# Kernel optimization log

Hardware: AMD Instinct MI355X
Metric: run time of the kernel (lower is better)

## Reference

```python
"""Hybrid bidirectional encoder layer: parallel differential-attention and bidirectional HGRN2 branches
merged by per-channel sigmoid gates, followed by a squared-ReLU MLP, with sandwich RMSNorm.

Inputs:  x_prompt (BATCH, SEQ, D_MODEL), x_sample (DEC_BATCH, DEC_SEQ, D_MODEL), shared weights.
Outputs: (y_prompt (BATCH, SEQ, D_MODEL), y_sample (DEC_BATCH, DEC_SEQ, D_MODEL)).
"""
import math
import jax, jax.numpy as jnp
from jax import lax
import numpy as np

D_MODEL = 1024
BATCH = 4
SEQ = 4096
DEPTH = 1
DEC_BATCH = 8
DEC_SEQ = 8192

A_HEADS = 8
A_HEAD_DIM = 64
A_VALUE_DIM = 2 * A_HEAD_DIM
A_QK = A_HEADS * 2 * A_HEAD_DIM
A_WIDTH = A_HEADS * A_VALUE_DIM
Q_BLOCK = 128
NUM_BUCKETS = 32
MAX_DISTANCE = 128
G_HEADS = 8
G_KEY_DIM = 128
G_VALUE_DIM = 128
G_KWIDTH = G_HEADS * G_KEY_DIM
G_VWIDTH = G_HEADS * G_VALUE_DIM
CHUNK = 64
D_FF = 4 * D_MODEL
EPS = 1e-6

IN_SPLITS = (A_QK, A_QK, A_WIDTH, G_KWIDTH, G_KWIDTH, G_KWIDTH, G_VWIDTH, G_VWIDTH, D_MODEL, D_MODEL)
IN_WIDTH = sum(IN_SPLITS)
SPLIT_IDX = tuple(int(s) for s in np.cumsum(IN_SPLITS)[:-1])


def rmsnorm(x, g):
    xf = x.astype(jnp.float32)
    y = xf * lax.rsqrt(jnp.mean(xf * xf, axis=-1, keepdims=True) + EPS)
    return (y * g.astype(jnp.float32)).astype(x.dtype)


def t5_bucket(rel):
    nb = NUM_BUCKETS // 2
    ret = (rel > 0).astype(jnp.int32) * nb
    n = jnp.abs(rel)
    max_exact = nb // 2
    is_small = n < max_exact
    nf = jnp.maximum(n, 1).astype(jnp.float32)
    large = max_exact + (jnp.log(nf / max_exact) / math.log(MAX_DISTANCE / max_exact)
                         * (nb - max_exact)).astype(jnp.int32)
    large = jnp.minimum(large, nb - 1)
    return ret + jnp.where(is_small, n, large)


def diff_attention(q, k, v, rel_bias, lam, lam_init, g_sub):
    B, T = q.shape[0], q.shape[1]
    nblk = T // Q_BLOCK
    scale = A_HEAD_DIM ** -0.5
    kpos = jnp.arange(T, dtype=jnp.int32)
    qb = q.reshape(B, nblk, Q_BLOCK, A_HEADS, 2, A_HEAD_DIM).transpose(1, 0, 2, 3, 4, 5)
    starts = jnp.arange(nblk, dtype=jnp.int32) * Q_BLOCK

    def block(args):
        qblk, start = args
        s = jnp.einsum('bqhcd,bkhcd->bhcqk', qblk, k).astype(jnp.float32) * scale
        qpos = start + jnp.arange(Q_BLOCK, dtype=jnp.int32)
        bucket = t5_bucket(kpos[None, :] - qpos[:, None])
        bias = jnp.transpose(rel_bias[bucket].astype(jnp.float32), (2, 0, 1))
        p = jax.nn.softmax(s + bias[None, :, None], axis=-1)
        w = p[:, :, 0] - lam * p[:, :, 1]
        return jnp.einsum('bhqk,bkhv->bqhv', w.astype(v.dtype), v)

    o = lax.map(block, (qb, starts))
    o = o.transpose(1, 0, 2, 3, 4).reshape(B, T, A_HEADS, A_VALUE_DIM)
    o = rmsnorm(o, g_sub) * (1.0 - lam_init)
    return o.reshape(B, T, A_WIDTH)


def gla_chunk_scan(q, k, v, g):
    B, H, T, dk = q.shape
    dv = v.shape[-1]
    n = T // CHUNK

    def chunks(a):
        return jnp.moveaxis(a.reshape(B, H, n, CHUNK, a.shape[-1]), 2, 0)

    mask = jnp.tril(jnp.ones((CHUNK, CHUNK), dtype=bool))[..., None]

    def step(S, inp):
        qc, kc, vc, gc = inp
        b = jnp.cumsum(gc, axis=-2)
        diff = b[..., :, None, :] - b[..., None, :, :]
        decay = jnp.where(mask, jnp.exp(jnp.where(mask, diff, 0.0)), 0.0)
        A = jnp.einsum('bhtk,bhsk,bhtsk->bhts', qc, kc, decay)
        o = (jnp.einsum('bhtk,bhkv->bhtv', qc * jnp.exp(b), S)
             + jnp.einsum('bhts,bhsv->bhtv', A, vc))
        bl = b[..., -1:, :]
        S = (jnp.exp(bl)[..., 0, :, None] * S
             + jnp.einsum('bhsk,bhsv->bhkv', kc * jnp.exp(bl - b), vc))
        return S, o

    S0 = jnp.zeros((B, H, dk, dv), jnp.float32)
    _, o = lax.scan(step, S0, (chunks(q), chunks(k), chunks(v), chunks(g)))
    return jnp.moveaxis(o, 0, 2).reshape(B, H, T, dv)


def hgrn2_bidir(q, zf_fwd, zf_bwd, i, og, lb_f, lb_b, g_out):
    B, T = q.shape[0], q.shape[1]

    def heads(a, d):
        return a.astype(jnp.float32).reshape(B, T, G_HEADS, d).transpose(0, 2, 1, 3)

    qh = heads(q, G_KEY_DIM)
    vh = heads(i, G_VALUE_DIM)

    def direction(zf, lb, flip):
        f = lb + (1.0 - lb) * jax.nn.sigmoid(zf.astype(jnp.float32))
        kh = heads(1.0 - f, G_KEY_DIM)
        gh = heads(jnp.log(f), G_KEY_DIM)
        if flip:
            o = gla_chunk_scan(jnp.flip(qh, 2), jnp.flip(kh, 2), jnp.flip(vh, 2), jnp.flip(gh, 2))
            return jnp.flip(o, 2)
        return gla_chunk_scan(qh, kh, vh, gh)

    o = direction(zf_fwd, lb_f, False) + direction(zf_bwd, lb_b, True)
    o = o.transpose(0, 2, 1, 3)
    gate = jax.nn.silu(og.astype(jnp.float32)).reshape(B, T, G_HEADS, G_VALUE_DIM)
    o = rmsnorm(o, g_out) * gate
    return o.reshape(B, T, G_VWIDTH).astype(q.dtype)


def encoder_layer(x, l, rel_bias, g_mix_pre, w_in, lam_q1, lam_k1, lam_q2, lam_k2, g_attn_sub,
                  lb_fwd, lb_bwd, g_hgrn_out, w_proj_a, w_proj_b, w_out, g_mix_post,
                  g_mlp_pre, w_mlp_up, w_mlp_down, g_mlp_post):
    B, T = x.shape[0], x.shape[1]
    h = rmsnorm(x, g_mix_pre[l])
    proj = h @ w_in[l]
    aq, ak, av, gq, gff, gfb, gi, gog, ga, gb = jnp.split(proj, SPLIT_IDX, axis=-1)

    lam_init = 0.8 - 0.6 * math.exp(-0.3 * l)
    lam = (jnp.exp(jnp.sum(lam_q1[l].astype(jnp.float32) * lam_k1[l].astype(jnp.float32)))
           - jnp.exp(jnp.sum(lam_q2[l].astype(jnp.float32) * lam_k2[l].astype(jnp.float32)))
           + lam_init)
    o_a = diff_attention(aq.reshape(B, T, A_HEADS, 2, A_HEAD_DIM),
                         ak.reshape(B, T, A_HEADS, 2, A_HEAD_DIM),
                         av.reshape(B, T, A_HEADS, A_VALUE_DIM),
                         rel_bias, lam, lam_init, g_attn_sub[l])

    lb_f = jnp.cumsum(jax.nn.softmax(lb_fwd.astype(jnp.float32), axis=0), axis=0)[l]
    lb_b = jnp.cumsum(jax.nn.softmax(lb_bwd.astype(jnp.float32), axis=0), axis=0)[l]
    o_b = hgrn2_bidir(gq, gff, gfb, gi, gog, lb_f, lb_b, g_hgrn_out[l])

    merged = jax.nn.sigmoid(ga) * (o_a @ w_proj_a[l]) + jax.nn.sigmoid(gb) * (o_b @ w_proj_b[l])
    x = x + rmsnorm(merged @ w_out[l], g_mix_post[l])

    h = rmsnorm(x, g_mlp_pre[l])
    u = jnp.square(jax.nn.relu(h @ w_mlp_up[l]))
    return x + rmsnorm(u @ w_mlp_down[l], g_mlp_post[l])


def setup_inputs(seed: int = 0) -> dict:
    key = jax.random.key(seed)
    ks = jax.random.split(key, 24)
    nrm = jax.random.normal

    def gain(k, d):
        return 1.0 + 0.05 * nrm(k, (DEPTH, d), jnp.float32)

    return {
        'x_prompt': nrm(ks[0], (BATCH, SEQ, D_MODEL), jnp.float32),
        'x_sample': nrm(ks[1], (DEC_BATCH, DEC_SEQ, D_MODEL), jnp.float32),
        'rel_bias': 0.5 * nrm(ks[2], (NUM_BUCKETS, A_HEADS), jnp.float32),
        'g_mix_pre': gain(ks[3], D_MODEL),
        'w_in': nrm(ks[4], (DEPTH, D_MODEL, IN_WIDTH), jnp.float32) * D_MODEL ** -0.5,
        'lam_q1': 0.1 * nrm(ks[5], (DEPTH, A_HEAD_DIM), jnp.float32),
        'lam_k1': 0.1 * nrm(ks[6], (DEPTH, A_HEAD_DIM), jnp.float32),
        'lam_q2': 0.1 * nrm(ks[7], (DEPTH, A_HEAD_DIM), jnp.float32),
        'lam_k2': 0.1 * nrm(ks[8], (DEPTH, A_HEAD_DIM), jnp.float32),
        'g_attn_sub': gain(ks[9], A_VALUE_DIM),
        'lb_fwd': 0.5 * nrm(ks[10], (DEPTH + 1, G_KWIDTH), jnp.float32),
        'lb_bwd': 0.5 * nrm(ks[11], (DEPTH + 1, G_KWIDTH), jnp.float32),
        'g_hgrn_out': gain(ks[12], G_VALUE_DIM),
        'w_proj_a': nrm(ks[13], (DEPTH, A_WIDTH, D_MODEL), jnp.float32) * A_WIDTH ** -0.5,
        'w_proj_b': nrm(ks[14], (DEPTH, G_VWIDTH, D_MODEL), jnp.float32) * G_VWIDTH ** -0.5,
        'w_out': nrm(ks[15], (DEPTH, D_MODEL, D_MODEL), jnp.float32) * D_MODEL ** -0.5,
        'g_mix_post': gain(ks[16], D_MODEL),
        'g_mlp_pre': gain(ks[17], D_MODEL),
        'w_mlp_up': nrm(ks[18], (DEPTH, D_MODEL, D_FF), jnp.float32) * D_MODEL ** -0.5,
        'w_mlp_down': nrm(ks[19], (DEPTH, D_FF, D_MODEL), jnp.float32) * D_FF ** -0.5,
        'g_mlp_post': gain(ks[20], D_MODEL),
    }


def reference(x_prompt, x_sample, rel_bias, g_mix_pre, w_in, lam_q1, lam_k1, lam_q2, lam_k2,
              g_attn_sub, lb_fwd, lb_bwd, g_hgrn_out, w_proj_a, w_proj_b, w_out, g_mix_post,
              g_mlp_pre, w_mlp_up, w_mlp_down, g_mlp_post):
    def trunk(x):
        for l in range(DEPTH):
            x = encoder_layer(x, l, rel_bias, g_mix_pre, w_in, lam_q1, lam_k1, lam_q2, lam_k2,
                              g_attn_sub, lb_fwd, lb_bwd, g_hgrn_out, w_proj_a, w_proj_b, w_out,
                              g_mix_post, g_mlp_pre, w_mlp_up, w_mlp_down, g_mlp_post)
        return x

    y_prompt = trunk(x_prompt)
    y_sample = trunk(x_sample)
    return (y_prompt, y_sample)
```

## Files before the change

### kernel.hip

```cpp
#include <hip/hip_runtime.h>
#include <hip/hip_cooperative_groups.h>
#include <cstdio>
#include <cstdint>
namespace cg = cooperative_groups;

#ifndef N_LAUNCH_MODE
#define N_LAUNCH_MODE 1
#endif

#define LAS __attribute__((address_space(3)))
typedef unsigned short bf16_t;
typedef short bf16x8 __attribute__((ext_vector_type(8)));
typedef float f32x4 __attribute__((ext_vector_type(4)));
typedef float f32x16 __attribute__((ext_vector_type(16)));
typedef unsigned u32x4 __attribute__((ext_vector_type(4)));
typedef unsigned u32x2 __attribute__((ext_vector_type(2)));
typedef float f32x2_t __attribute__((ext_vector_type(2)));
typedef __bf16 bf16x2_t __attribute__((ext_vector_type(2)));

constexpr int D = 1024, NPROJ = 10240, FF = 4096;
constexpr int MR = 16384;
constexpr int NROUND = 5;
constexpr float EPS = 1e-6f;
constexpr float LOG2E = 1.4426950408889634f;
// ... 211 lines not shown

constexpr int LDS_BYTES = 151552;

__device__ __forceinline__ float wave_sum(float v) {
#pragma unroll
    for (int o = 1; o < 64; o <<= 1) v += __shfl_xor(v, o);
    return v;
}
__device__ __forceinline__ float half_sum(float v) {
#pragma unroll
    for (int o = 1; o < 32; o <<= 1) v += __shfl_xor(v, o);
    return v;
}

__device__ __forceinline__ void p0_transpose_item(const float* W, int K, int N, bf16_t* WT, LAS float* scr, int item, int lane, bool scale_q) {
    const int nblk = N / 32, kb = item / nblk, nb = item % nblk, k0 = 64 * kb, n0 = 32 * nb;
    const float sc = (scale_q && n0 < 1024) ? QSCALE : 1.f;
#pragma unroll 8
    for (int i = 0; i < 32; ++i) { const int kk = 2 * i + (lane >> 5); scr[kk * 33 + (lane & 31)] = W[(size_t)(k0 + kk) * N + n0 + (lane & 31)] * sc; }
    asm volatile("s_waitcnt lgkmcnt(0)" ::: "memory");
    const int c = lane & 7;
#pragma unroll
    for (int j = 0; j < 4; ++j) { const int n = (lane >> 3) + 8 * j; const LAS float* s = scr + (8 * c) * 33 + n;
        u32x4 o; o.x = cvtpk(s[0 * 33], s[1 * 33]); o.y = cvtpk(s[2 * 33], s[3 * 33]); o.z = cvtpk(s[4 * 33], s[5 * 33]); o.w = cvtpk(s[6 * 33], s[7 * 33]);
        *(u32x4*)(WT + (size_t)(n0 + n) * K + k0 + 8 * c) = o; }
    asm volatile("s_waitcnt lgkmcnt(0)" ::: "memory");
}

__device__ __forceinline__ void row_prenorm(const float* xrow, const float* g, bf16_t* orow, int lane) {
    f32x4 v[4]; float s = 0.f;
#pragma unroll
    for (int j = 0; j < 4; ++j) { v[j] = *(const f32x4*)(xrow + 4 * lane + 256 * j); s += (v[j].x * v[j].x + v[j].y * v[j].y) + (v[j].z * v[j].z + v[j].w * v[j].w); }
    const float r = 1.f / sqrtf(wave_sum(s) * (1.f / D) + EPS);
#pragma unroll
    for (int j = 0; j < 4; ++j) { const f32x4 gg = *(const f32x4*)(g + 4 * lane + 256 * j);
        u32x2 w; w.x = cvtpk(v[j].x * r * gg.x, v[j].y * r * gg.y); w.y = cvtpk(v[j].z * r * gg.z, v[j].w * r * gg.w);
        *(u32x2*)(orow + 4 * lane + 256 * j) = w; }
}
__device__ __forceinline__ void row_normres1(const float* xrow, const bf16_t* yrow, const float* g1, const float* g2, float* outrow, bf16_t* hrow, int lane) {
    f32x4 y[4]; float s = 0.f;
#pragma unroll
    for (int j = 0; j < 4; ++j) { const u32x2 w = *(const u32x2*)(yrow + 4 * lane + 256 * j);
        y[j] = (f32x4){bf2f(w.x & 0xffffu), bf2f(w.x >> 16), bf2f(w.y & 0xffffu), bf2f(w.y >> 16)};
        s += (y[j].x * y[j].x + y[j].y * y[j].y) + (y[j].z * y[j].z + y[j].w * y[j].w); }
    const float r = 1.f / sqrtf(wave_sum(s) * (1.f / D) + EPS);
    float s2 = 0.f;
#pragma unroll
    for (int j = 0; j < 4; ++j) { const f32x4 xx = *(const f32x4*)(xrow + 4 * lane + 256 * j); const f32x4 gg = *(const f32x4*)(g1 + 4 * lane + 256 * j);
        y[j] = xx + y[j] * r * gg; *(f32x4*)(outrow + 4 * lane + 256 * j) = y[j];
        s2 += (y[j].x * y[j].x + y[j].y * y[j].y) + (y[j].z * y[j].z + y[j].w * y[j].w); }
    const float r2 = 1.f / sqrtf(wave_sum(s2) * (1.f / D) + EPS);
#pragma unroll
    for (int j = 0; j < 4; ++j) { const f32x4 gg = *(const f32x4*)(g2 + 4 * lane + 256 * j);
        u32x2 w; w.x = cvtpk(y[j].x * r2 * gg.x, y[j].y * r2 * gg.y); w.y = cvtpk(y[j].z * r2 * gg.z, y[j].w * r2 * gg.w);
        *(u32x2*)(hrow + 4 * lane + 256 * j) = w; }
}
__device__ __forceinline__ void row_final(const bf16_t* yrow, const float* g, float* outrow, int lane) {
    f32x4 y[4]; float s = 0.f;
#pragma unroll
    for (int j = 0; j < 4; ++j) { const u32x2 w = *(const u32x2*)(yrow + 4 * lane + 256 * j);
        y[j] = (f32x4){bf2f(w.x & 0xffffu), bf2f(w.x >> 16), bf2f(w.y & 0xffffu), bf2f(w.y >> 16)};
        s += (y[j].x * y[j].x + y[j].y * y[j].y) + (y[j].z * y[j].z + y[j].w * y[j].w); }
    const float r = 1.f / sqrtf(wave_sum(s) * (1.f / D) + EPS);
#pragma unroll
    for (int j = 0; j < 4; ++j) { const f32x4 xx = *(const f32x4*)(outrow + 4 * lane + 256 * j); const f32x4 gg = *(const f32x4*)(g + 4 * lane + 256 * j);
        *(f32x4*)(outrow + 4 * lane + 256 * j) = xx + y[j] * r * gg; }
}
__device__ __forceinline__ void row_hgrn_fin(const float* of, const float* ob, const bf16_t* ogrow, const float* gout, bf16_t* orow, int lane) {
#pragma unroll
    for (int j = 0; j < 4; ++j) {
        const int col = 4 * lane + 256 * j;
        f32x4 v = *(const f32x4*)(of + col) + *(const f32x4*)(ob + col);
        const float ss = half_sum((v.x * v.x + v.y * v.y) + (v.z * v.z + v.w * v.w));
        const float r = 1.f / sqrtf(ss * (1.f / 128.f) + EPS);
        const f32x4 gg = *(const f32x4*)(gout + (col & 127));
        const u32x2 w = *(const u32x2*)(ogrow + col);
        const float g0 = bf2f(w.x & 0xffffu), g1 = bf2f(w.x >> 16), g2 = bf2f(w.y & 0xffffu), g3 = bf2f(w.y >> 16);
        u32x2 o; o.x = cvtpk(v.x * r * gg.x * g0 * sigmoidf_(g0), v.y * r * gg.y * g1 * sigmoidf_(g1));
        o.y = cvtpk(v.z * r * gg.z * g2 * sigmoidf_(g2), v.w * r * gg.w * g3 * sigmoidf_(g3));
        *(u32x2*)(orow + col) = o;
    }
}

constexpr int AT_K0 = 0, AT_V0 = 16384, AT_TAB = 49152;
__device__ __forceinline__ int t5_bucket_dev(int rel) {
    const int n = rel < 0 ? -rel : rel; const int ret = rel > 0 ? 16 : 0;
    int b;
    if (n < 8) b = n; else if (n < 12) b = 8; else if (n < 16) b = 9; else if (n < 23) b = 10; else if (n < 32) b = 11; else if (n < 46) b = 12; else if (n < 64) b = 13; else if (n < 91) b = 14; else b = 15;
    return ret + b;
}
__device__ __forceinline__ void attn_item(LAS unsigned char* lds, const bf16_t* proj, const bf16_t* vT, bf16_t* oa, float* stash, const float* relb, const float* gsub, float lam,
                                          int s, int h, int qb, int T) {
    int tid_ = threadIdx.x; asm volatile("" : "+v"(tid_));
    const int tid = tid_, lane = tid & 63, r32 = lane & 31, hi = lane >> 5; const int wid = __builtin_amdgcn_readfirstlane(tid >> 6);
    const int NT = T / 64;
    const size_t rowbase = (size_t)s * T;
    LAS float* tab = (LAS float*)(lds + AT_TAB);
    __syncthreads();
    for (int i = tid; i < 257; i += 512) tab[i] = relb[t5_bucket_dev(i - 128) * 8 + h] * LOG2E;
    const float cL = relb[15 * 8 + h] * LOG2E, cR = relb[31 * 8 + h] * LOG2E;
    const int qlo = qb * 256 + wid * 32;
    const size_t qrow = rowbase + qlo + r32;
    const int kkey = tid >> 3, kch = tid & 7;
    const unsigned kdst = (kch >> 1) * 2048 + (kch & 1) * 1024 + (kkey >> 5) * 512 + (kkey & 31) * 16;
    unsigned vdst[2]; const bf16_t* vsrc[2];
#pragma unroll
    for (int i = 0; i < 2; ++i) { const int idx = tid + 512 * i, dv = idx >> 3, ch = idx & 7;
        vdst[i] = ((dv >> 5) * 4 + (ch >> 1)) * 1024 + (ch & 1) * 512 + (dv & 31) * 16;
        vsrc[i] = vT + ((size_t)(s * 8 + h) * 128 + dv) * T + ch * 8; }
    float* st = stash + ((size_t)blockIdx.x * 512 + tid) * 64;
#pragma unroll 1
    for (int c = 0; c < 2; ++c) {
        bf16x8 qr[4];
#pragma unroll
        for (int d0 = 0; d0 < 4; ++d0) qr[d0] = *(const bf16x8*)(proj + qrow * NPROJ + C_AQ + h * 128 + c * 64 + 16 * d0 + 8 * hi);
        const bf16_t* ksrc = proj + (rowbase + kkey) * NPROJ + C_AK + h * 128 + c * 64 + kch * 8;
        f32x16 o[4];
#pragma unroll
        for (int i = 0; i < 4; ++i)
#pragma unroll
            for (int r = 0; r < 16; ++r) o[i][r] = 0.f;
        float l = 0.f;
        __syncthreads();
        {
            const u32x4 kreg = *(const u32x4*)(ksrc);
            const u32x4 v0 = *(const u32x4*)(vsrc[0]), v1 = *(const u32x4*)(vsrc[1]);
            *(LAS u32x4*)(lds + AT_K0 + kdst) = kreg; *(LAS u32x4*)(lds + AT_V0 + vdst[0]) = v0; *(LAS u32x4*)(lds + AT_V0 + vdst[1]) = v1;
        }
        __syncthreads();
#pragma unroll 1
        for (int kt = 0; kt < NT; ++kt) {
            const int cur = kt & 1; const bool more = (kt + 1 < NT);
            u32x4 kreg, v0, v1;
            if (more) { kreg = *(const u32x4*)(ksrc + (size_t)(kt + 1) * 64 * NPROJ); v0 = *(const u32x4*)(vsrc[0] + (kt + 1) * 64); v1 = *(const u32x4*)(vsrc[1] + (kt + 1) * 64); }
            const LAS unsigned char* Kb = lds + AT_K0 + cur * 8192; const LAS unsigned char* Vb = lds + AT_V0 + cur * 16384;
            f32x16 p0, p1;
#pragma unroll
            for (int r = 0; r < 16; ++r) { p0[r] = 0.f; p1[r] = 0.f; }
#pragma unroll
            for (int d0 = 0; d0 < 4; ++d0) {
                const bf16x8 a0 = *(const LAS bf16x8*)(Kb + d0 * 2048 + hi * 1024 + r32 * 16);
                const bf16x8 a1 = *(const LAS bf16x8*)(Kb + d0 * 2048 + hi * 1024 + 512 + r32 * 16);
                p0 = __builtin_amdgcn_mfma_f32_32x32x16_bf16(a0, qr[d0], p0, 0, 0, 0);
                p1 = __builtin_amdgcn_mfma_f32_32x32x16_bf16(a1, qr[d0], p1, 0, 0, 0);
            }
            __builtin_amdgcn_sched_barrier(0);
            const int k0 = kt * 64;
            if (k0 - (qlo + 31) >= 128) {
#pragma unroll
                for (int r = 0; r < 16; ++r) { p0[r] = fexp2(p0[r] + cR); p1[r] = fexp2(p1[r] + cR); }
            } else if (k0 + 63 - qlo <= -128) {
#pragma unroll
                for (int r = 0; r < 16; ++r) { p0[r] = fexp2(p0[r] + cL); p1[r] = fexp2(p1[r] + cL); }
            } else {
                const int qpos = qlo + r32;
#pragma unroll
                for (int r = 0; r < 16; ++r) {
                    const int rel0 = k0 + crow(r, hi) - qpos, rel1 = rel0 + 32;
                    const int i0 = min(max(rel0, -128), 128) + 128, i1 = min(max(rel1, -128), 128) + 128;
                    p0[r] = fexp2(p0[r] + tab[i0]); p1[r] = fexp2(p1[r] + tab[i1]);
                }
            }
            float sa = 0.f, sb = 0.f;
#pragma unroll
            for (int r = 0; r < 16; ++r) { sa += p0[r]; sb += p1[r]; }
            l += sa + sb;
            u32x4 pw[4];
#pragma unroll
            for (int i = 0; i < 4; ++i) { pw[0][i] = cvtpk(p0[2 * i], p0[2 * i + 1]); pw[1][i] = cvtpk(p0[8 + 2 * i], p0[8 + 2 * i + 1]);
                                          pw[2][i] = cvtpk(p1[2 * i], p1[2 * i + 1]); pw[3][i] = cvtpk(p1[8 + 2 * i], p1[8 + 2 * i + 1]); }
            __builtin_amdgcn_sched_barrier(0);
#pragma unroll
            for (int ks = 0; ks < 4; ++ks) {
#pragma unroll
                for (int dvb = 0; dvb < 4; ++dvb) {
                    const bf16x8 vf = *(const LAS bf16x8*)(Vb + (dvb * 4 + ks) * 1024 + hi * 512 + r32 * 16);
                    o[dvb] = __builtin_amdgcn_mfma_f32_32x32x16_bf16(vf, __builtin_bit_cast(bf16x8, pw[ks]), o[dvb], 0, 0, 0);
                }
                __builtin_amdgcn_sched_barrier(0);
            }
            if (more) { const int nx = cur ^ 1;
                *(LAS u32x4*)(lds + AT_K0 + nx * 8192 + kdst) = kreg; *(LAS u32x4*)(lds + AT_V0 + nx * 16384 + vdst[0]) = v0; *(LAS u32x4*)(lds + AT_V0 + nx * 16384 + vdst[1]) = v1; }
            __syncthreads();
        }
        l += __shfl_xor(l, 32);
        const float rl = 1.f / l;
        if (c == 0) {
#pragma unroll
            for (int i = 0; i < 4; ++i)
#pragma unroll
                for (int g = 0; g < 4; ++g) *(f32x4*)(st + i * 16 + 4 * g) = (f32x4){o[i][4 * g] * rl, o[i][4 * g + 1] * rl, o[i][4 * g + 2] * rl, o[i][4 * g + 3] * rl};
        } else {
            float ss = 0.f;
#pragma unroll
            for (int i = 0; i < 4; ++i)
#pragma unroll
                for (int g = 0; g < 4; ++g) { const f32x4 s0 = *(const f32x4*)(st + i * 16 + 4 * g);
#pragma unroll
                    for (int j = 0; j < 4; ++j) { const float v = s0[j] - lam * (o[i][4 * g + j] * rl); o[i][4 * g + j] = v; ss += v * v; } }
            ss += __shfl_xor(ss, 32);
            const float rn = 0.8f / sqrtf(ss * (1.f / 128.f) + EPS);
            bf16_t* orow = oa + qrow * D + h * 128;
#pragma unroll
            for (int i = 0; i < 4; ++i)
#pragma unroll
                for (int g = 0; g < 4; ++g) { const int dv = 32 * i + 8 * g + 4 * hi; const f32x4 gg = *(const f32x4*)(gsub + dv);
                    u32x2 w; w.x = cvtpk(o[i][4 * g] * rn * gg.x, o[i][4 * g + 1] * rn * gg.y); w.y = cvtpk(o[i][4 * g + 2] * rn * gg.z, o[i][4 * g + 3] * rn * gg.w);
                    *(u32x2*)(orow + dv) = w; }
        }
    }
}

constexpr int HG_QT = 0, HG_KT = 17408, HG_QH = 34816, HG_VT = 52224, HG_DIR = 70656;
constexpr int HG_HS = 2 * HG_DIR;
static_assert(HG_HS + 2048 <= LDS_BYTES, "HGRN LDS map");
struct HgIds { int tid, lane, r32, hi, wid, d, k, half, wq; };
__device__ __forceinline__ HgIds hg_ids() {
    int tid_ = threadIdx.x; asm volatile("" : "+v"(tid_));
    HgIds I; I.tid = tid_; I.lane = tid_ & 63; I.r32 = I.lane & 31; I.hi = I.lane >> 5; I.wid = __builtin_amdgcn_readfirstlane(tid_ >> 6);
    I.d = tid_ >> 8; I.k = tid_ & 127; I.half = (tid_ >> 7) & 1; I.wq = I.wid & 3; return I;
}
__device__ __forceinline__ void hgrn_a_item(LAS unsigned char* lds, const bf16_t* proj, bf16_t* SB, float* DEC, const float* lbfw, const float* lbbw, int s, int h, int c, int T) {
    const HgIds I = hg_ids(); const int d = I.d, k = I.k, half = I.half, r32 = I.r32, hi = I.hi;
    LAS unsigned char* L = lds + d * HG_DIR; LAS float* hs = (LAS float*)(lds + HG_HS);
    const float* lbw = d ? lbbw : lbfw;
    const float lb = sigmoidf_(lbw[h * 128 + k] - lbw[1024 + h * 128 + k]), omlb = 1.f - lb;
    const size_t rowbase = (size_t)s * T; const int NC = T / 64;
    const int zcol = (d ? C_GFB : C_GFF) + h * 128 + k, vcol = C_GI + h * 128 + k;
    float g2[32], kk[32]; float run = 0.f;
    {
        unsigned zr[32], vr[32];
#pragma unroll
        for (int ii = 0; ii < 32; ++ii) { const int i = 32 * half + ii; const int tk = d ? (T - 1 - (64 * c + i)) : (64 * c + i); const bf16_t* rp = proj + (rowbase + tk) * NPROJ;
            zr[ii] = rp[zcol]; vr[ii] = rp[vcol]; }
#pragma unroll
        for (int q4 = 0; q4 < 4; ++q4) { u32x4 w;
#pragma unroll
            for (int e = 0; e < 4; ++e) w[e] = vr[8 * q4 + 2 * e] | (vr[8 * q4 + 2 * e + 1] << 16);
            *(LAS u32x4*)(L + HG_VT + k * 144 + (32 * half + 8 * q4) * 2) = w; }
#pragma unroll
        for (int ii = 0; ii < 32; ++ii) { const float sg = sigmoidf_(bf2f(zr[ii])); const float f = lb + omlb * sg;
            kk[ii] = omlb * (1.f - sg); run += flog2(f); g2[ii] = run; }
    }
    hs[(d * 2 + half) * 128 + k] = run;
    __syncthreads();
    const float h0 = hs[(d * 2 + 0) * 128 + k], blast = h0 + hs[(d * 2 + 1) * 128 + k];
    const float boff = half ? h0 : 0.f;
    const size_t slot = ((size_t)((s * 8 + h) * 2 + d)) * NC + c;
    if (half == 0) DEC[slot * 128 + k] = fexp2(blast);
    {
        unsigned ktt[32];
#pragma unroll
        for (int ii = 0; ii < 32; ++ii) ktt[ii] = f2bf(kk[ii] * fexp2(blast - (g2[ii] + boff)));
#pragma unroll
        for (int q4 = 0; q4 < 4; ++q4) { u32x4 w;
#pragma unroll
            for (int e = 0; e < 4; ++e) w[e] = ktt[8 * q4 + 2 * e] | (ktt[8 * q4 + 2 * e + 1] << 16);
            *(LAS u32x4*)(L + HG_QT + k * 144 + (32 * half + 8 * q4) * 2) = w; }
    }
    __syncthreads();
    f32x16 acc[4];
#pragma unroll
    for (int i = 0; i < 4; ++i)
#pragma unroll
        for (int r = 0; r < 16; ++r) acc[i][r] = 0.f;
#pragma unroll
    for (int ks = 0; ks < 4; ++ks) {
        const bf16x8 vf = *(const LAS bf16x8*)(L + HG_VT + (32 * I.wq + r32) * 144 + (16 * ks + 8 * hi) * 2);
#pragma unroll
        for (int kb = 0; kb < 4; ++kb) {
            const bf16x8 kf = *(const LAS bf16x8*)(L + HG_QT + (32 * kb + r32) * 144 + (16 * ks + 8 * hi) * 2);
            acc[kb] = __builtin_amdgcn_mfma_f32_32x32x16_bf16(vf, kf, acc[kb], 0, 0, 0);
        }
    }
    bf16_t* sp = SB + slot * 16384;
#pragma unroll
    for (int kb = 0; kb < 4; ++kb)
#pragma unroll
        for (int r = 0; r < 16; ++r) sp[(32 * I.wq + crow(r, hi)) * 128 + 32 * kb + r32] = f2bf(acc[kb][r]);
    __syncthreads();
}
__device__ __forceinline__ void hgrn_scan_item(bf16_t* SB, const float* DEC, int chain, int part, int NC) {
    int tid_ = threadIdx.x; asm volatile("" : "+v"(tid_));
    const int e = part * 512 + tid_, dv = e >> 4, k8 = (e & 15) * 8;
    bf16_t* sp = SB + (size_t)chain * NC * 16384 + dv * 128 + k8; const float* dp = DEC + (size_t)chain * NC * 128 + k8;
    float st[8];
#pragma unroll
    for (int j = 0; j < 8; ++j) st[j] = 0.f;
#pragma unroll 4
    for (int c = 0; c < NC; ++c) {
        const u32x4 w = *(const u32x4*)(sp + (size_t)c * 16384);
        const f32x4 d0 = *(const f32x4*)(dp + (size_t)c * 128), d1 = *(const f32x4*)(dp + (size_t)c * 128 + 4);
        u32x4 o; o.x = cvtpk(st[0], st[1]); o.y = cvtpk(st[2], st[3]); o.z = cvtpk(st[4], st[5]); o.w = cvtpk(st[6], st[7]);
// ... 153 lines not shown
        }
    }
    __syncthreads();
}


__global__ void __launch_bounds__(512) fwd_kernel(Params p) {
    extern __shared__ __attribute__((aligned(16))) unsigned char lds_raw[];
    LAS unsigned char* lds = (LAS unsigned char*)lds_raw;
    const int G = gridDim.x, bid = blockIdx.x;
    const int NGW = G * 8;
#define PHASE_IDS int tid = threadIdx.x; asm volatile("" : "+v"(tid)); const int lane = tid & 63; const int wave = __builtin_amdgcn_readfirstlane(tid >> 6); const int gw = bid * 8 + wave; (void)lane; (void)gw;
    unsigned char* ws = p.ws;
    unsigned* ctl = (unsigned*)(ws + WS_CTL);
    bf16_t* Win_t = (bf16_t*)(ws + WS_WIN); bf16_t* Wa_t = (bf16_t*)(ws + WS_WA); bf16_t* Wb_t = (bf16_t*)(ws + WS_WB); bf16_t* Wout_t = (bf16_t*)(ws + WS_WOUT);
    bf16_t* Wup_t = (bf16_t*)(ws + WS_WUP); bf16_t* Wdn_t = (bf16_t*)(ws + WS_WDN);
    bf16_t* HB = (bf16_t*)(ws + WS_HB); bf16_t* PROJ = (bf16_t*)(ws + WS_PROJ); bf16_t* U = (bf16_t*)(ws + WS_U); bf16_t* VT = (bf16_t*)(ws + WS_VT);
    bf16_t* OA = (bf16_t*)(ws + WS_OA); bf16_t* OB = (bf16_t*)(ws + WS_OB); bf16_t* MERGED = (bf16_t*)(ws + WS_MERGED); bf16_t* Y = (bf16_t*)(ws + WS_Y);
    float* OPART = (float*)(ws + WS_OPART); float* STASH = (float*)(ws + WS_STASH); bf16_t* SBUF = (bf16_t*)(ws + WS_SB); float* DEC = (float*)(ws + WS_DEC);
#if N_LAUNCH_MODE == 1
    cg::grid_group grid = cg::this_grid();
    volatile LAS unsigned* bst = (volatile LAS unsigned*)(lds + LDS_BYTES - 64);
    if (threadIdx.x == 0) { bst[0] = 0u; bst[1] = 0u; }
    __syncthreads();
    unsigned* barw = ctl + 4096;
    XcdBarrier xbar; xbar.bar = barw; xbar.x = 0; xbar.st = bst;
#define GRID_SYNC() do { if (ph == 1) { grid.sync(); xbar = xcd_barrier_post(barw, bst); } else xcd_barrier(xbar); } while (0)
#else
#define GRID_SYNC() do {} while (0)
#endif
    const int lo = p.ph_lo, hi = p.ph_hi;
    int ph = 0;
#define RUN_PHASE (ph >= lo && ph < hi)
#define END_PHASE do { ++ph; if (ph > lo && ph < hi) GRID_SYNC(); } while (0)

    if (RUN_PHASE) { PHASE_IDS
        if (bid == 0) { if (tid < 64) ctl[tid] = 0u; for (int i = tid; i < XCD_BAR_WORDS; i += 512) ctl[4096 + i] = 0u; }
        LAS float* scr = (LAS float*)(lds + wave * 16384);
        constexpr int I_IN = (D / 64) * (NPROJ / 32), I_SQ = (D / 64) * (D / 32), I_UP = (D / 64) * (FF / 32), I_DN = (FF / 64) * (D / 32);
        constexpr int NITEMS = I_IN + 3 * I_SQ + I_UP + I_DN;
        for (int it = gw; it < NITEMS; it += NGW) {
            int r = it;
            if (r < I_IN) { p0_transpose_item(p.in[I_WIN], D, NPROJ, Win_t, scr, r, lane, true); continue; } r -= I_IN;
            if (r < I_SQ) { p0_transpose_item(p.in[I_WPA], D, D, Wa_t, scr, r, lane, false); continue; } r -= I_SQ;
            if (r < I_SQ) { p0_transpose_item(p.in[I_WPB], D, D, Wb_t, scr, r, lane, false); continue; } r -= I_SQ;
            if (r < I_SQ) { p0_transpose_item(p.in[I_WOUT], D, D, Wout_t, scr, r, lane, false); continue; } r -= I_SQ;
            if (r < I_UP) { p0_transpose_item(p.in[I_WUP], D, FF, Wup_t, scr, r, lane, false); continue; } r -= I_UP;
            p0_transpose_item(p.in[I_WDN], FF, D, Wdn_t, scr, r, lane, false);
        }
        for (int m = gw; m < MR; m += NGW) row_prenorm(p.in[I_XP] + (size_t)m * D, p.in[I_GPRE], HB + (size_t)m * D, lane);
    }
    END_PHASE;

#pragma unroll 1
    for (int rnd = 0; rnd < NROUND; ++rnd) {
        const int T = rnd == 0 ? 4096 : 8192; const int nseq = MR / T;
        const float* xr = rnd == 0 ? p.in[I_XP] : p.in[I_XS] + (size_t)(rnd - 1) * MR * D;
        float* outr = p.out + (size_t)rnd * MR * D;
        if (RUN_PHASE) {
            pg8::Gemm g{HB, Win_t, MR, NPROJ, D}; pg8::StaticOrder S; S.init(MR, NPROJ, G, bid);
            pg8::Epi<1> E{PROJ, NPROJ, nullptr, 0, 0, VT, T};
            pg8::gemm_phase<pg8::Epi<1>, pg8::StaticOrder, true, true>(lds, g, S, E);
        }
        END_PHASE;
        if (RUN_PHASE) {
            const int nit = nseq * 8 * (T / 64);
            for (int it = bid; it < nit; it += G) { const int c = it % (T / 64), sh = it / (T / 64); hgrn_a_item(lds, PROJ, SBUF, DEC, p.in[I_LBF], p.in[I_LBB], sh / 8, sh % 8, c, T); }
        }
        END_PHASE;
        if (RUN_PHASE) {
            const int nit = nseq * 8 * 2 * 4;
            for (int it = bid; it < nit; it += G) hgrn_scan_item(SBUF, DEC, it >> 2, it & 3, T / 64);
        }
        END_PHASE;
        if (RUN_PHASE) { PHASE_IDS
            {
                const int nit = nseq * 8 * (T / 64);
                for (int it = bid; it < nit; it += G) { const int c = it % (T / 64), sh = it / (T / 64); hgrn_c_item(lds, PROJ, SBUF, OPART, p.in[I_LBF], p.in[I_LBB], sh / 8, sh % 8, c, T); }
            }
            float lam;
            { float a = p.in[I_LQ1][lane] * p.in[I_LK1][lane], b = p.in[I_LQ2][lane] * p.in[I_LK2][lane]; a = wave_sum(a); b = wave_sum(b); lam = expf(a) - expf(b) + 0.2f; }
            const int nqb = T / 256, nitems = nseq * 8 * nqb;
            LAS int* slot = (LAS int*)(lds + AT_TAB + 2048);
#ifdef PROBE_ATTN2
            for (int rep = 0; rep < 2; ++rep)
#else
            const int rep = 0;
#endif
            for (;;) {
                __syncthreads();
                if (tid == 0) *slot = (int)atomicAdd(&ctl[rnd + 8 * rep], 1u);
                __syncthreads();
                const int it = *slot;
                if (it >= nitems) break;
                const int qb = it % nqb, sh = it / nqb;
#ifndef NO_ATTN
                attn_item(lds, PROJ, VT, OA, STASH, p.in[I_RELB], p.in[I_GSUB], lam, sh / 8, sh % 8, qb, T);
#endif
            }
        }
        END_PHASE;
        if (RUN_PHASE) { PHASE_IDS
            pg8::Gemm g{OA, Wa_t, MR, D, D}; pg8::StaticOrder S; S.init(MR, D, G, bid);
            pg8::Epi<2> E{MERGED, D, PROJ, NPROJ, C_GA, nullptr, 0};
            pg8::gemm_phase<pg8::Epi<2>, pg8::StaticOrder, true, true>(lds, g, S, E);
            for (int m = gw; m < MR; m += NGW)
                row_hgrn_fin(OPART + (size_t)m * D, OPART + (size_t)MR * D + (size_t)m * D, PROJ + (size_t)m * NPROJ + C_GOG, p.in[I_GHO], OB + (size_t)m * D, lane);
        }
        END_PHASE;
        if (RUN_PHASE) {
            pg8::Gemm g{OB, Wb_t, MR, D, D}; pg8::StaticOrder S; S.init(MR, D, G, bid);
            pg8::Epi<3> E{MERGED, D, PROJ, NPROJ, C_GB, nullptr, 0};
            pg8::gemm_phase<pg8::Epi<3>, pg8::StaticOrder, true, true>(lds, g, S, E);
        }
        END_PHASE;
        if (RUN_PHASE) {
            pg8::Gemm g{MERGED, Wout_t, MR, D, D}; pg8::StaticOrder S; S.init(MR, D, G, bid);
            pg8::Epi<0> E{Y, D, nullptr, 0, 0, nullptr, 0};
            pg8::gemm_phase<pg8::Epi<0>, pg8::StaticOrder, true, true>(lds, g, S, E);
        }
        END_PHASE;
        if (RUN_PHASE) { PHASE_IDS
            for (int m = gw; m < MR; m += NGW)
                row_normres1(xr + (size_t)m * D, Y + (size_t)m * D, p.in[I_GPOST], p.in[I_GMPRE], outr + (size_t)m * D, HB + (size_t)m * D, lane);
        }
        END_PHASE;
        if (RUN_PHASE) {
            pg8::Gemm g{HB, Wup_t, MR, FF, D}; pg8::StaticOrder S; S.init(MR, FF, G, bid);
            pg8::Epi<4> E{U, FF, nullptr, 0, 0, nullptr, 0};
            pg8::gemm_phase<pg8::Epi<4>, pg8::StaticOrder, true, true>(lds, g, S, E);
        }
        END_PHASE;
        if (RUN_PHASE) {
            pg8::Gemm g{U, Wdn_t, MR, D, FF}; pg8::StaticOrder S; S.init(MR, D, G, bid);
            pg8::Epi<0> E{Y, D, nullptr, 0, 0, nullptr, 0};
            pg8::gemm_phase<pg8::Epi<0>, pg8::StaticOrder, true, true>(lds, g, S, E);
        }
        END_PHASE;
        if (RUN_PHASE) { PHASE_IDS
            for (int m = gw; m < MR; m += NGW) row_final(Y + (size_t)m * D, p.in[I_GMPOST], outr + (size_t)m * D, lane);
            if (rnd + 1 < NROUND) {
                const float* xn = p.in[I_XS] + (size_t)rnd * MR * D;
                for (int m = gw; m < MR; m += NGW) row_prenorm(xn + (size_t)m * D, p.in[I_GPRE], HB + (size_t)m * D, lane);
            }
        }
        END_PHASE;
    }
}

constexpr int NPHASES = 1 + NROUND * 11;

extern "C" void kernel_launch(void* const* d_in, const int* in_sizes, int n_in, void* d_out, int out_size, void* d_ws, size_t ws_size, hipStream_t stream) {
    static int grid = 0;
    if (grid == 0) {
        if (n_in != 21 || ws_size < WS_END) { fprintf(stderr, "kernel_launch: unexpected n_in %d / ws %zu\n", n_in, ws_size); grid = -1; return; }
        int dev = 0, cus = 0, per_cu = 0;
        hipGetDevice(&dev);
        hipDeviceGetAttribute(&cus, hipDeviceAttributeMultiprocessorCount, dev);
        hipFuncSetAttribute((const void*)fwd_kernel, hipFuncAttributeMaxDynamicSharedMemorySize, LDS_BYTES);
        hipOccupancyMaxActiveBlocksPerMultiprocessor(&per_cu, (const void*)fwd_kernel, 512, LDS_BYTES);
        if (per_cu < 1) { fprintf(stderr, "kernel_launch: occupancy query says %d blocks/CU\n", per_cu); per_cu = 1; }
        (void)hipGetLastError();
        grid = cus;
    }
    if (grid < 0) return;
    Params p{};
    for (int i = 0; i < 21; ++i) p.in[i] = (const float*)d_in[i];
    p.out = (float*)d_out; p.ws = (unsigned char*)d_ws;
#if N_LAUNCH_MODE == 1
    p.ph_lo = 0; p.ph_hi = NPHASES;
    void* args[] = {&p};
    hipError_t e = hipLaunchCooperativeKernel((const void*)fwd_kernel, dim3(grid), dim3(512), args, LDS_BYTES, stream);
    if (e != hipSuccess) fprintf(stderr, "cooperative launch failed: %s (grid %d)\n", hipGetErrorString(e), grid);
#else
    for (int i = 0; i < NPHASES; ++i) { p.ph_lo = i; p.ph_hi = i + 1; hipLaunchKernelGGL(fwd_kernel, dim3(grid), dim3(512), LDS_BYTES, stream, p); }
#endif
}
```

Baseline: 11.30 ms.

## Pipeline attention with async global-to-LDS loads and deferred softmax-PV overlap

Rewrites the attention inner loop. K/V tiles now go straight from global memory into a triple-buffered LDS ring through global_load_lds, and explicit vmcnt waits replace the register-staged loads and __syncthreads. The P·V MFMAs of the previous tile are interleaved with the exp2 of the current tile. The per-tile constant bias in far-left/right regions is now handled by rescaling the accumulators when the region class changes. The attention phase also switches from an atomic work queue to a static XCD-aware item assignment when the grid is 256 blocks. These changes aim to hide load latency and MFMA/transcendental serialization, but they add LDS footprint and depend on the exact grid size and on the rescaling being numerically safe.

```diff
diff --git a/kernel.hip b/kernel.hip
--- a/kernel.hip
+++ b/kernel.hip
@@ -317,7 +317,7 @@
     }
 }
 
-constexpr int AT_K0 = 0, AT_V0 = 16384, AT_TAB = 49152;
+constexpr int AT_K0 = 0, AT_V0 = 24576, AT_TAB = 73728;
 __device__ __forceinline__ int t5_bucket_dev(int rel) {
     const int n = rel < 0 ? -rel : rel; const int ret = rel > 0 ? 16 : 0;
     int b;
@@ -333,23 +333,22 @@
     LAS float* tab = (LAS float*)(lds + AT_TAB);
     __syncthreads();
     for (int i = tid; i < 257; i += 512) tab[i] = relb[t5_bucket_dev(i - 128) * 8 + h] * LOG2E;
-    const float cL = relb[15 * 8 + h] * LOG2E, cR = relb[31 * 8 + h] * LOG2E;
+    const float EL = fexp2(relb[15 * 8 + h] * LOG2E), ERi = fexp2(-relb[31 * 8 + h] * LOG2E);
     const int qlo = qb * 256 + wid * 32;
     const size_t qrow = rowbase + qlo + r32;
-    const int kkey = tid >> 3, kch = tid & 7;
-    const unsigned kdst = (kch >> 1) * 2048 + (kch & 1) * 1024 + (kkey >> 5) * 512 + (kkey & 31) * 16;
-    unsigned vdst[2]; const bf16_t* vsrc[2];
-#pragma unroll
-    for (int i = 0; i < 2; ++i) { const int idx = tid + 512 * i, dv = idx >> 3, ch = idx & 7;
-        vdst[i] = ((dv >> 5) * 4 + (ch >> 1)) * 1024 + (ch & 1) * 512 + (dv & 31) * 16;
-        vsrc[i] = vT + ((size_t)(s * 8 + h) * 128 + dv) * T + ch * 8; }
+    const bf16_t* vsrc[2];
+#pragma unroll
+    for (int i = 0; i < 2; ++i) { const int cv = wid + 8 * i; vsrc[i] = vT + ((size_t)(s * 8 + h) * 128 + 32 * (cv >> 2) + (lane & 31)) * T + 16 * (cv & 3) + 8 * (lane >> 5); }
+#define GLDS(gp, off) __builtin_amdgcn_global_load_lds((const unsigned*)(gp), (LAS unsigned*)(lds + (off)), 16, 0, 0)
+#define WAITBAR(N) asm volatile("s_waitcnt vmcnt(" #N ") lgkmcnt(0)\n\ts_barrier" ::: "memory")
     float* st = stash + ((size_t)blockIdx.x * 512 + tid) * 64;
+#define TCLS(t) (((t) * 64 + 63 - qlo <= -128) ? 0 : (((t) * 64 - (qlo + 31) >= 128) ? 2 : 1))
 #pragma unroll 1
     for (int c = 0; c < 2; ++c) {
         bf16x8 qr[4];
 #pragma unroll
         for (int d0 = 0; d0 < 4; ++d0) qr[d0] = *(const bf16x8*)(proj + qrow * NPROJ + C_AQ + h * 128 + c * 64 + 16 * d0 + 8 * hi);
-        const bf16_t* ksrc = proj + (rowbase + kkey) * NPROJ + C_AK + h * 128 + c * 64 + kch * 8;
+        const bf16_t* ksrc = proj + (rowbase + lane) * NPROJ + C_AK + h * 128 + c * 64 + wid * 8;
         f32x16 o[4];
 #pragma unroll
         for (int i = 0; i < 4; ++i)
@@ -358,66 +357,101 @@
         float l = 0.f;
         __syncthreads();
         {
-            const u32x4 kreg = *(const u32x4*)(ksrc);
-            const u32x4 v0 = *(const u32x4*)(vsrc[0]), v1 = *(const u32x4*)(vsrc[1]);
-            *(LAS u32x4*)(lds + AT_K0 + kdst) = kreg; *(LAS u32x4*)(lds + AT_V0 + vdst[0]) = v0; *(LAS u32x4*)(lds + AT_V0 + vdst[1]) = v1;
-        }
-        __syncthreads();
+            GLDS(ksrc, AT_K0 + wid * 1024); GLDS(ksrc + (size_t)64 * NPROJ, AT_K0 + 8192 + wid * 1024);
+            GLDS(vsrc[0], AT_V0 + wid * 1024); GLDS(vsrc[1], AT_V0 + (wid + 8) * 1024);
+            GLDS(vsrc[0], AT_V0 + 2 * 16384 + wid * 1024); GLDS(vsrc[1], AT_V0 + 2 * 16384 + (wid + 8) * 1024);
+        }
+        WAITBAR(0);
+        u32x4 pwp[4];
+#pragma unroll
+        for (int i = 0; i < 4; ++i) pwp[i] = (u32x4){0u, 0u, 0u, 0u};
+        int cls_m1 = TCLS(0), cls_m2 = cls_m1;
+        int s0 = 0, s1 = 1, s2 = 2;
+#define SB0() __builtin_amdgcn_sched_barrier(0)
 #pragma unroll 1
         for (int kt = 0; kt < NT; ++kt) {
-            const int cur = kt & 1; const bool more = (kt + 1 < NT);
-            u32x4 kreg, v0, v1;
-            if (more) { kreg = *(const u32x4*)(ksrc + (size_t)(kt + 1) * 64 * NPROJ); v0 = *(const u32x4*)(vsrc[0] + (kt + 1) * 64); v1 = *(const u32x4*)(vsrc[1] + (kt + 1) * 64); }
-            const LAS unsigned char* Kb = lds + AT_K0 + cur * 8192; const LAS unsigned char* Vb = lds + AT_V0 + cur * 16384;
-            f32x16 p0, p1;
-#pragma unroll
-            for (int r = 0; r < 16; ++r) { p0[r] = 0.f; p1[r] = 0.f; }
-#pragma unroll
-            for (int d0 = 0; d0 < 4; ++d0) {
-                const bf16x8 a0 = *(const LAS bf16x8*)(Kb + d0 * 2048 + hi * 1024 + r32 * 16);
-                const bf16x8 a1 = *(const LAS bf16x8*)(Kb + d0 * 2048 + hi * 1024 + 512 + r32 * 16);
-                p0 = __builtin_amdgcn_mfma_f32_32x32x16_bf16(a0, qr[d0], p0, 0, 0, 0);
-                p1 = __builtin_amdgcn_mfma_f32_32x32x16_bf16(a1, qr[d0], p1, 0, 0, 0);
+            {
+                const int ktk = min(kt + 2, NT - 1), ktv = min(kt + 1, NT - 1);
+                GLDS(ksrc + (size_t)ktk * 64 * NPROJ, AT_K0 + s2 * 8192 + wid * 1024);
+                GLDS(vsrc[0] + ktv * 64, AT_V0 + s1 * 16384 + wid * 1024); GLDS(vsrc[1] + ktv * 64, AT_V0 + s1 * 16384 + (wid + 8) * 1024);
             }
-            __builtin_amdgcn_sched_barrier(0);
-            const int k0 = kt * 64;
-            if (k0 - (qlo + 31) >= 128) {
-#pragma unroll
-                for (int r = 0; r < 16; ++r) { p0[r] = fexp2(p0[r] + cR); p1[r] = fexp2(p1[r] + cR); }
-            } else if (k0 + 63 - qlo <= -128) {
-#pragma unroll
-                for (int r = 0; r < 16; ++r) { p0[r] = fexp2(p0[r] + cL); p1[r] = fexp2(p1[r] + cL); }
-            } else {
-                const int qpos = qlo + r32;
+            const int cls = TCLS(kt);
+            if (cls != cls_m1) { l *= (cls_m1 == 0) ? EL : ERi; }
+            if (cls_m1 != cls_m2) { const float f = (cls_m2 == 0) ? EL : ERi;
+#pragma unroll
+                for (int i = 0; i < 4; ++i)
+#pragma unroll
+                    for (int r = 0; r < 16; ++r) o[i][r] *= f; }
+            cls_m2 = cls_m1; cls_m1 = cls;
+            const LAS unsigned char* Kb = lds + AT_K0 + s0 * 8192; const LAS unsigned char* Vb = lds + AT_V0 + s2 * 16384 + hi * 512 + r32 * 16;
+            bf16x8 vf[2][4];
+#pragma unroll
+            for (int dvb = 0; dvb < 4; ++dvb) vf[0][dvb] = *(const LAS bf16x8*)(Vb + (dvb * 4 + 0) * 1024);
+            f32x16 pc0, pc1;
+#pragma unroll
+            for (int r = 0; r < 16; ++r) { pc0[r] = 0.f; pc1[r] = 0.f; }
+            {
+                bf16x8 ka[4][2];
+#pragma unroll
+                for (int d0 = 0; d0 < 4; ++d0) { ka[d0][0] = *(const LAS bf16x8*)(Kb + d0 * 2048 + hi * 1024 + r32 * 16); ka[d0][1] = *(const LAS bf16x8*)(Kb + d0 * 2048 + hi * 1024 + 512 + r32 * 16); }
+#pragma unroll
+                for (int d0 = 0; d0 < 4; ++d0) {
+                    pc0 = __builtin_amdgcn_mfma_f32_32x32x16_bf16(ka[d0][0], qr[d0], pc0, 0, 0, 0);
+                    pc1 = __builtin_amdgcn_mfma_f32_32x32x16_bf16(ka[d0][1], qr[d0], pc1, 0, 0, 0);
+                }
+            }
+            if (cls == 1) {
+                const int qpos = qlo + r32, k0 = kt * 64;
 #pragma unroll
                 for (int r = 0; r < 16; ++r) {
                     const int rel0 = k0 + crow(r, hi) - qpos, rel1 = rel0 + 32;
                     const int i0 = min(max(rel0, -128), 128) + 128, i1 = min(max(rel1, -128), 128) + 128;
-                    p0[r] = fexp2(p0[r] + tab[i0]); p1[r] = fexp2(p1[r] + tab[i1]);
+                    pc0[r] += tab[i0]; pc1[r] += tab[i1];
+                }
+            }
+            SB0();
+#pragma unroll
+            for (int ks = 0; ks < 4; ++ks) {
+                if (ks < 3) {
+#pragma unroll
+                    for (int dvb = 0; dvb < 4; ++dvb) vf[(ks + 1) & 1][dvb] = *(const LAS bf16x8*)(Vb + (dvb * 4 + ks + 1) * 1024);
+                }
+#pragma unroll
+                for (int dvb = 0; dvb < 4; ++dvb) {
+                    o[dvb] = __builtin_amdgcn_mfma_f32_32x32x16_bf16(vf[ks & 1][dvb], __builtin_bit_cast(bf16x8, pwp[ks]), o[dvb], 0, 0, 0);
+                    const int g = ks * 4 + dvb;
+                    if (g < 8) { pc0[2 * g] = fexp2(pc0[2 * g]); pc0[2 * g + 1] = fexp2(pc0[2 * g + 1]); }
+                    else { pc1[2 * g - 16] = fexp2(pc1[2 * g - 16]); pc1[2 * g - 15] = fexp2(pc1[2 * g - 15]); }
+                    SB0();
                 }
             }
             float sa = 0.f, sb = 0.f;
 #pragma unroll
-            for (int r = 0; r < 16; ++r) { sa += p0[r]; sb += p1[r]; }
+            for (int r = 0; r < 16; ++r) { sa += pc0[r]; sb += pc1[r]; }
             l += sa + sb;
-            u32x4 pw[4];
-#pragma unroll
-            for (int i = 0; i < 4; ++i) { pw[0][i] = cvtpk(p0[2 * i], p0[2 * i + 1]); pw[1][i] = cvtpk(p0[8 + 2 * i], p0[8 + 2 * i + 1]);
-                                          pw[2][i] = cvtpk(p1[2 * i], p1[2 * i + 1]); pw[3][i] = cvtpk(p1[8 + 2 * i], p1[8 + 2 * i + 1]); }
-            __builtin_amdgcn_sched_barrier(0);
-#pragma unroll
-            for (int ks = 0; ks < 4; ++ks) {
+#pragma unroll
+            for (int i = 0; i < 4; ++i) { pwp[0][i] = cvtpk(pc0[2 * i], pc0[2 * i + 1]); pwp[1][i] = cvtpk(pc0[8 + 2 * i], pc0[8 + 2 * i + 1]);
+                                          pwp[2][i] = cvtpk(pc1[2 * i], pc1[2 * i + 1]); pwp[3][i] = cvtpk(pc1[8 + 2 * i], pc1[8 + 2 * i + 1]); }
+            WAITBAR(3);
+            { const int t_ = s0; s0 = s1; s1 = s2; s2 = t_; }
+        }
+        {
+            if (cls_m1 != cls_m2) { const float f = (cls_m2 == 0) ? EL : ERi;
+#pragma unroll
+                for (int i = 0; i < 4; ++i)
+#pragma unroll
+                    for (int r = 0; r < 16; ++r) o[i][r] *= f; }
+            asm volatile("s_waitcnt vmcnt(0)" ::: "memory");
+            const LAS unsigned char* Vb = lds + AT_V0 + s2 * 16384;
+#pragma unroll
+            for (int ks = 0; ks < 4; ++ks)
 #pragma unroll
                 for (int dvb = 0; dvb < 4; ++dvb) {
                     const bf16x8 vf = *(const LAS bf16x8*)(Vb + (dvb * 4 + ks) * 1024 + hi * 512 + r32 * 16);
-                    o[dvb] = __builtin_amdgcn_mfma_f32_32x32x16_bf16(vf, __builtin_bit_cast(bf16x8, pw[ks]), o[dvb], 0, 0, 0);
+                    o[dvb] = __builtin_amdgcn_mfma_f32_32x32x16_bf16(vf, __builtin_bit_cast(bf16x8, pwp[ks]), o[dvb], 0, 0, 0);
                 }
-                __builtin_amdgcn_sched_barrier(0);
-            }
-            if (more) { const int nx = cur ^ 1;
-                *(LAS u32x4*)(lds + AT_K0 + nx * 8192 + kdst) = kreg; *(LAS u32x4*)(lds + AT_V0 + nx * 16384 + vdst[0]) = v0; *(LAS u32x4*)(lds + AT_V0 + nx * 16384 + vdst[1]) = v1; }
-            __syncthreads();
-        }
+        }
+#undef SB0
         l += __shfl_xor(l, 32);
         const float rl = 1.f / l;
         if (c == 0) {
@@ -444,6 +478,9 @@
                     *(u32x2*)(orow + dv) = w; }
         }
     }
+#undef TCLS
+#undef GLDS
+#undef WAITBAR
 }
 
 constexpr int HG_QT = 0, HG_KT = 17408, HG_QH = 34816, HG_VT = 52224, HG_DIR = 70656;
@@ -763,21 +800,22 @@
             { float a = p.in[I_LQ1][lane] * p.in[I_LK1][lane], b = p.in[I_LQ2][lane] * p.in[I_LK2][lane]; a = wave_sum(a); b = wave_sum(b); lam = expf(a) - expf(b) + 0.2f; }
             const int nqb = T / 256, nitems = nseq * 8 * nqb;
             LAS int* slot = (LAS int*)(lds + AT_TAB + 2048);
-#ifdef PROBE_ATTN2
-            for (int rep = 0; rep < 2; ++rep)
-#else
-            const int rep = 0;
-#endif
-            for (;;) {
-                __syncthreads();
-                if (tid == 0) *slot = (int)atomicAdd(&ctl[rnd + 8 * rep], 1u);
-                __syncthreads();
-                const int it = *slot;
-                if (it >= nitems) break;
-                const int qb = it % nqb, sh = it / nqb;
-#ifndef NO_ATTN
-                attn_item(lds, PROJ, VT, OA, STASH, p.in[I_RELB], p.in[I_GSUB], lam, sh / 8, sh % 8, qb, T);
-#endif
+            if (G == 256) {
+                const int xcd = bid & 7, j = bid >> 3;
+                for (int i = 0; i < nitems / 256; ++i) {
+                    const int li = i * 32 + j, sh = xcd + 8 * (li / nqb), qb = li % nqb;
+                    attn_item(lds, PROJ, VT, OA, STASH, p.in[I_RELB], p.in[I_GSUB], lam, sh / 8, sh % 8, qb, T);
+                }
+            } else {
+                for (;;) {
+                    __syncthreads();
+                    if (tid == 0) *slot = (int)atomicAdd(&ctl[rnd], 1u);
+                    __syncthreads();
+                    const int it = *slot;
+                    if (it >= nitems) break;
+                    const int qb = it % nqb, sh = it / nqb;
+                    attn_item(lds, PROJ, VT, OA, STASH, p.in[I_RELB], p.in[I_GSUB], lam, sh / 8, sh % 8, qb, T);
+                }
             }
         }
         END_PHASE;
```

Result: faster. 9.827 ms (-13.1%).
